# Optimization experiments

Measured on AMD Instinct MI355X. Metric: run time of the kernel, lower is better.

## Reference

```python
"""One inference step of a 1-layer hybrid streaming encoder with parallel head groups.

Each layer: RMSNorm -> one combined input projection whose columns are split between
(A) multi-scale retention (8 heads, per-head decay, chunkwise-recurrent form, per-token causal)
and (B) differential attention (4 heads, two softmax maps per head, learned lambda, block-causal
chunk mask, partial rotary on the first quarter of each q/k component). Each branch is
multiplied by its own SiLU gate; the branch outputs are concatenated and sent through one
output projection; plain residual add. A final RMSNorm closes the trunk.

Inputs:
  x_prompt   (BATCH, SEQ, D_MODEL)          first chunks of new streams, positions 0..SEQ-1
  x_sample   (DEC_BATCH, DEC_SEQ, D_MODEL)  next frames of running streams, positions PAST_LEN..
  cache_k    (DEPTH, DEC_BATCH, PAST_LEN, DIFF_HEADS, DIFF_DV)  rotated keys (2 x DIFF_DK per head)
  cache_v    (DEPTH, DEC_BATCH, PAST_LEN, DIFF_HEADS, DIFF_DV)  values
  state_ret  (DEPTH, DEC_BATCH, RET_HEADS, RET_DK, RET_DV)      retention state
  weights: norm_g (DEPTH, D_MODEL), w_in (DEPTH, D_MODEL, IN_WIDTH), w_out (DEPTH, MIX_WIDTH, D_MODEL),
           ret_norm_g (DEPTH, RET_WIDTH), diff_norm_g (DEPTH, DIFF_DV),
           lam_q1/lam_k1/lam_q2/lam_k2 (DEPTH, DIFF_DK), final_norm_g (D_MODEL,)
Returns (y_prompt, y_sample, state_ret_prompt, state_ret_sample, k_prompt, v_prompt, k_sample, v_sample):
  y_prompt          (BATCH, SEQ, D_MODEL)
  y_sample          (DEC_BATCH, DEC_SEQ, D_MODEL)
  state_ret_prompt  (DEPTH, BATCH, RET_HEADS, RET_DK, RET_DV)
  state_ret_sample  (DEPTH, DEC_BATCH, RET_HEADS, RET_DK, RET_DV)
  k_prompt, v_prompt (DEPTH, BATCH, SEQ, DIFF_HEADS, DIFF_DV)
  k_sample, v_sample (DEPTH, DEC_BATCH, DEC_SEQ, DIFF_HEADS, DIFF_DV)
"""
import math
import jax, jax.numpy as jnp
from jax import lax

D_MODEL = 1024
BATCH = 4
SEQ = 8192
DEPTH = 1
DEC_BATCH = 32
DEC_SEQ = 64
PAST_LEN = 1024

CHUNK = 64
RET_HEADS = 8
RET_DK = 64
RET_DV = 64
RET_QK = RET_HEADS * RET_DK
RET_WIDTH = RET_HEADS * RET_DV
RET_THETA = 10000.0
DIFF_HEADS = 4
DIFF_DK = 64
DIFF_DV = 2 * DIFF_DK
DIFF_QK = DIFF_HEADS * 2 * DIFF_DK
DIFF_WIDTH = DIFF_HEADS * DIFF_DV
ROPE_THETA = 500000.0
ROPE_DIM = DIFF_DK // 4
MIX_WIDTH = RET_WIDTH + DIFF_WIDTH
Q_BLOCK = 128
EPS = 1e-6
NEG_BIG = -1e30
IN_SIZES = (RET_QK, RET_QK, RET_WIDTH, RET_WIDTH, DIFF_QK, DIFF_QK, DIFF_WIDTH, DIFF_WIDTH)
IN_SPLITS = tuple(sum(IN_SIZES[:i + 1]) for i in range(len(IN_SIZES) - 1))
IN_WIDTH = sum(IN_SIZES)


def rmsnorm(x, g):
    xf = x.astype(jnp.float32)
    y = xf * lax.rsqrt(jnp.mean(xf * xf, axis=-1, keepdims=True) + EPS)
    return (y * g.astype(jnp.float32)).astype(x.dtype)


def rotary_tables(pos, dim, theta):
    inv_freq = 1.0 / (theta ** (jnp.arange(0, dim, 2, dtype=jnp.float32) / dim))
    ang = pos[:, None] * inv_freq[None, :]
    return jnp.cos(ang), jnp.sin(ang)


def rotate_half(x, cos, sin):
    half = x.shape[-1] // 2
    x1, x2 = x[..., :half], x[..., half:]
    cos = cos.astype(x.dtype)
    sin = sin.astype(x.dtype)
    return jnp.concatenate([x1 * cos - x2 * sin, x2 * cos + x1 * sin], axis=-1)


def retention_log_decay():
    return jnp.log1p(-jnp.exp2(-5.0 - jnp.arange(RET_HEADS, dtype=jnp.float32)))


def branch_inputs(x, norm_g, w_in, pos):
    b, l, _ = x.shape
    h = rmsnorm(x, norm_g)
    z = jnp.einsum('bld,de->ble', h, w_in)
    rq, rk, rv, rg, dq, dk, dv, dg = jnp.split(z, IN_SPLITS, axis=-1)
    rcos, rsin = rotary_tables(pos, RET_DK, RET_THETA)
    rcos, rsin = rcos[None, :, None, :], rsin[None, :, None, :]
    rq = rotate_half(rq.reshape(b, l, RET_HEADS, RET_DK), rcos, rsin)
    rk = rotate_half(rk.reshape(b, l, RET_HEADS, RET_DK), rcos, rsin) * (RET_DK ** -0.5)
    rv = rv.reshape(b, l, RET_HEADS, RET_DV)
    dcos, dsin = rotary_tables(pos, ROPE_DIM, ROPE_THETA)
    dcos, dsin = dcos[None, :, None, None, :], dsin[None, :, None, None, :]

    def partial_rope(t):
        t = t.reshape(b, l, DIFF_HEADS, 2, DIFF_DK)
        return jnp.concatenate([rotate_half(t[..., :ROPE_DIM], dcos, dsin), t[..., ROPE_DIM:]], axis=-1)

    dq = partial_rope(dq)
    dk = partial_rope(dk)
    dv = dv.reshape(b, l, DIFF_HEADS, DIFF_DV)
    return rq, rk, rv, rg, dq, dk, dv, dg


def retention_block(q, k, v, s, log_g):
    '''One block of retention, per-token causal. q,k (b,L,H,dk), v (b,L,H,dv), s (b,H,dk,dv).'''
    q = q.astype(jnp.float32)
    k = k.astype(jnp.float32)
    v = v.astype(jnp.float32)
    s = s.astype(jnp.float32)
    l = q.shape[1]
    idx = jnp.arange(l, dtype=jnp.float32)
    rel = idx[:, None] - idx[None, :]
    decay = jnp.where((rel >= 0)[None], jnp.exp(log_g[:, None, None] * jnp.maximum(rel, 0.0)[None]), 0.0)
    scores = jnp.einsum('bqhd,bkhd->bhqk', q, k) * decay[None]
    inner = jnp.einsum('bhqk,bkhe->bqhe', scores, v)
    q_decay = jnp.exp(log_g[None, :] * (idx[:, None] + 1.0))
    cross = jnp.einsum('bqhd,bhde->bqhe', q, s) * q_decay[None, :, :, None]
    k_decay = jnp.exp(log_g[None, :] * (l - 1.0 - idx[:, None]))
    s_new = (jnp.exp(log_g * l)[None, :, None, None] * s
             + jnp.einsum('bkhd,bkhe->bhde', k * k_decay[None, :, :, None], v))
    return inner + cross, s_new


def retention_prompt(q, k, v, log_g):
    b, l = q.shape[0], q.shape[1]
    nc = l // CHUNK

    def to_blocks(t):
        return t.reshape(b, nc, CHUNK, RET_HEADS, t.shape[-1]).swapaxes(0, 1)

    s0 = jnp.zeros((b, RET_HEADS, RET_DK, RET_DV), jnp.float32)

    def step(s, blk):
        qc, kc, vc = blk
        o, s = retention_block(qc, kc, vc, s, log_g)
        return s, o

    s, o = lax.scan(step, s0, (to_blocks(q), to_blocks(k), to_blocks(v)))
    return o.swapaxes(0, 1).reshape(b, l, RET_HEADS, RET_DV), s


def diff_attend(q, k, v, lam, mask):
    '''q (b,Lq,H,2,dk), k (b,Lk,H,2,dk), v (b,Lk,H,dv); mask (Lq,Lk) or None (all visible).'''
    logits = jnp.einsum('bqhcd,bkhcd->bhcqk', q, k, preferred_element_type=jnp.float32) * (DIFF_DK ** -0.5)
    if mask is not None:
        logits = jnp.where(mask, logits, NEG_BIG)
    p = jax.nn.softmax(logits, axis=-1)
    w = p[:, :, 0] - lam * p[:, :, 1]
    o = jnp.einsum('bhqk,bkhe->bqhe', w, v.astype(jnp.float32))
    return o.astype(v.dtype)


def diff_attention_prompt(q, k, v, lam):
    b, l = q.shape[0], q.shape[1]
    nb = l // Q_BLOCK
    q_blocks = q.reshape(b, nb, Q_BLOCK, DIFF_HEADS, 2, DIFF_DK).swapaxes(0, 1)
    key_chunk = jnp.arange(l) // CHUNK

    def one_block(args):
        q_blk, blk = args
        q_chunk = (blk * Q_BLOCK + jnp.arange(Q_BLOCK)) // CHUNK
        mask = key_chunk[None, :] <= q_chunk[:, None]
        return diff_attend(q_blk, k, v, lam, mask)

    o = lax.map(one_block, (q_blocks, jnp.arange(nb)))
    return o.swapaxes(0, 1).reshape(b, l, DIFF_HEADS, DIFF_DV)


def merge_branches(ret_o, ret_g, diff_o, diff_g, ret_norm_g, diff_norm_g, lambda_init, w_out):
    b, l = ret_o.shape[0], ret_o.shape[1]
    ret = rmsnorm(ret_o, ret_norm_g.reshape(RET_HEADS, RET_DV)).reshape(b, l, RET_WIDTH)
    dif = (rmsnorm(diff_o, diff_norm_g) * (1.0 - lambda_init)).reshape(b, l, DIFF_WIDTH)
    mixed = jnp.concatenate([jax.nn.silu(ret_g) * ret, jax.nn.silu(diff_g) * dif], axis=-1)
    return jnp.einsum('ble,ed->bld', mixed, w_out)


def setup_inputs(seed: int = 0) -> dict:
    key = jax.random.key(seed)
    ks = jax.random.split(key, 15)
    f32 = jnp.float32
    nrm = jax.random.normal
    return {
        'x_prompt': nrm(ks[0], (BATCH, SEQ, D_MODEL), f32),
        'x_sample': nrm(ks[1], (DEC_BATCH, DEC_SEQ, D_MODEL), f32),
        'cache_k': nrm(ks[2], (DEPTH, DEC_BATCH, PAST_LEN, DIFF_HEADS, DIFF_DV), f32),
        'cache_v': nrm(ks[3], (DEPTH, DEC_BATCH, PAST_LEN, DIFF_HEADS, DIFF_DV), f32),
        'state_ret': nrm(ks[4], (DEPTH, DEC_BATCH, RET_HEADS, RET_DK, RET_DV), f32),
        'norm_g': 1.0 + 0.02 * nrm(ks[5], (DEPTH, D_MODEL), f32),
        'w_in': nrm(ks[6], (DEPTH, D_MODEL, IN_WIDTH), f32) * (D_MODEL ** -0.5),
        'w_out': nrm(ks[7], (DEPTH, MIX_WIDTH, D_MODEL), f32) * (MIX_WIDTH ** -0.5),
        'ret_norm_g': 1.0 + 0.02 * nrm(ks[8], (DEPTH, RET_WIDTH), f32),
        'diff_norm_g': 1.0 + 0.02 * nrm(ks[9], (DEPTH, DIFF_DV), f32),
        'lam_q1': 0.1 * nrm(ks[10], (DEPTH, DIFF_DK), f32),
        'lam_k1': 0.1 * nrm(ks[11], (DEPTH, DIFF_DK), f32),
        'lam_q2': 0.1 * nrm(ks[12], (DEPTH, DIFF_DK), f32),
        'lam_k2': 0.1 * nrm(ks[13], (DEPTH, DIFF_DK), f32),
        'final_norm_g': 1.0 + 0.02 * nrm(ks[14], (D_MODEL,), f32),
    }


def reference(x_prompt, x_sample, cache_k, cache_v, state_ret, norm_g, w_in, w_out, ret_norm_g,
              diff_norm_g, lam_q1, lam_k1, lam_q2, lam_k2, final_norm_g):
    past = cache_k.shape[2]
    pos_p = jnp.arange(x_prompt.shape[1], dtype=jnp.float32)
    pos_s = past + jnp.arange(x_sample.shape[1], dtype=jnp.float32)
    log_g = retention_log_decay()
    xp, xs = x_prompt, x_sample
    bp, lp = xp.shape[0], xp.shape[1]
    bs = xs.shape[0]
    ret_p, ret_s, kp, vp, ks_new, vs_new = [], [], [], [], [], []
    for layer in range(DEPTH):
        lambda_init = 0.8 - 0.6 * math.exp(-0.3 * layer)
        lam = (jnp.exp(jnp.sum(lam_q1[layer].astype(jnp.float32) * lam_k1[layer].astype(jnp.float32)))
               - jnp.exp(jnp.sum(lam_q2[layer].astype(jnp.float32) * lam_k2[layer].astype(jnp.float32)))
               + lambda_init)
        rq, rk, rv, rg, dq, dk, dv, dg = branch_inputs(xp, norm_g[layer], w_in[layer], pos_p)
        ro, rs = retention_prompt(rq, rk, rv, log_g)
        do = diff_attention_prompt(dq, dk, dv, lam)
        xp = xp + merge_branches(ro.astype(xp.dtype), rg, do, dg, ret_norm_g[layer], diff_norm_g[layer],
                                 lambda_init, w_out[layer])
        ret_p.append(rs)
        kp.append(dk.reshape(bp, lp, DIFF_HEADS, DIFF_DV))
        vp.append(dv)
        srq, srk, srv, srg, sdq, sdk, sdv, sdg = branch_inputs(xs, norm_g[layer], w_in[layer], pos_s)
        sro, sst = retention_block(srq, srk, srv, state_ret[layer], log_g)
        k_all = jnp.concatenate(
            [cache_k[layer].reshape(bs, past, DIFF_HEADS, 2, DIFF_DK).astype(sdk.dtype), sdk], axis=1)
        v_all = jnp.concatenate([cache_v[layer].astype(sdv.dtype), sdv], axis=1)
        sdo = diff_attend(sdq, k_all, v_all, lam, None)
        xs = xs + merge_branches(sro.astype(xs.dtype), srg, sdo, sdg, ret_norm_g[layer], diff_norm_g[layer],
                                 lambda_init, w_out[layer])
        ret_s.append(sst)
        ks_new.append(sdk.reshape(bs, xs.shape[1], DIFF_HEADS, DIFF_DV))
        vs_new.append(sdv)
    y_prompt = rmsnorm(xp, final_norm_g)
    y_sample = rmsnorm(xs, final_norm_g)
    return (y_prompt, y_sample, jnp.stack(ret_p), jnp.stack(ret_s), jnp.stack(kp), jnp.stack(vp),
            jnp.stack(ks_new), jnp.stack(vs_new))
```

## Files before the change

kernel.hip:

```cpp
#include <hip/hip_runtime.h>
#include <hip/hip_cooperative_groups.h>
#include <cstdio>
#include <cstdint>
namespace cg = cooperative_groups;

#ifndef REP1
#define REP1 1
#endif
#ifndef REP3
#define REP3 1
#endif
#ifndef REP5
#define REP5 1
#endif
#ifndef REP0
#define REP0 1
#endif
#ifndef MULTI_LAUNCH
#define MULTI_LAUNCH 0
#endif

typedef unsigned short u16;
typedef short bf16x8 __attribute__((ext_vector_type(8)));
typedef float f32x4 __attribute__((ext_vector_type(4)));
// ... 154 lines not shown
        f32x4 v[2][4]; float ss[2] = {0.f, 0.f};
#pragma unroll
        for (int q = 0; q < 2; ++q) { const int rw = row + q; const float* src = rw < TP ? p.x_p + (size_t)rw * D : p.x_s + (size_t)(rw - TP) * D;
#pragma unroll
            for (int i = 0; i < 4; ++i) v[q][i] = __builtin_nontemporal_load((const f32x4*)(src + (lane + 64 * i) * 4)); }
        f32x4 g[4];
#pragma unroll
        for (int i = 0; i < 4; ++i) g[i] = *(const f32x4*)(p.norm_g + (lane + 64 * i) * 4);
#pragma unroll
        for (int q = 0; q < 2; ++q) {
#pragma unroll
            for (int i = 0; i < 4; ++i) ss[q] += v[q][i].x * v[q][i].x + v[q][i].y * v[q][i].y + v[q][i].z * v[q][i].z + v[q][i].w * v[q][i].w;
#pragma unroll
            for (int o = 32; o >= 1; o >>= 1) ss[q] += __shfl_xor(ss[q], o);
            const float rstd = rsqrtf(ss[q] * (1.f / 1024.f) + EPS);
#pragma unroll
            for (int i = 0; i < 4; ++i) {
                u32x2 w; w.x = pk2(v[q][i].x * rstd * g[i].x, v[q][i].y * rstd * g[i].y); w.y = pk2(v[q][i].z * rstd * g[i].z, v[q][i].w * rstd * g[i].w);
                *(u32x2*)(p.H + (size_t)(row + q) * D + (lane + 64 * i) * 4) = w;
            }
        }
    }
    float* tile0 = (float*)smem; float* tile1 = tile0 + 64 * 65;
    for (int t = bid; t < 1280; t += 2 * nb) {
        const bool two = t + nb < 1280;
        const TJob j0 = tjob(p, t), j1 = tjob(p, two ? t + nb : t);
        f32x4 v0[4], v1[4];
        tr_load(j0, v0, tid); if (two) tr_load(j1, v1, tid);
        __syncthreads();
        tr_put(v0, tile0, tid); if (two) tr_put(v1, tile1, tid);
        __syncthreads();
        tr_store(j0, tile0, tid); if (two) tr_store(j1, tile1, tid);
    }
    for (int i = bid * 256 + tid; i < 8192 * 40; i += nb * 256) {
        const int pos = i / 40, f = i % 40;
        const float inv = f < 32 ? exp2f(-13.287712379549449f * (float)f * (1.f / 32.f)) : exp2f(-18.931568569324174f * (float)(f - 32) * (1.f / 8.f));
        const float ang = (float)pos * inv;
        const double rev = (double)ang * 0.15915494309189535; const float fr = (float)(rev - rint(rev));
        const float sn = __builtin_amdgcn_sinf(fr), cs = __builtin_amdgcn_cosf(fr);
        if (f < 32) { p.cosR[pos * 32 + f] = cs; p.sinR[pos * 32 + f] = sn; } else { p.cosD[pos * 8 + f - 32] = cs; p.sinD[pos * 8 + f - 32] = sn; }
    }
}

DI void stage_store(float* stg, const float (&v0)[16], const float (&v1)[16], u16* base, size_t ld, int lane, bool nt = true) {
    const int r = lane & 31, h = lane >> 5;
#pragma unroll
    for (int i = 0; i < 16; ++i) { stg[crow(i, h) * 68 + r] = v0[i]; stg[crow(i, h) * 68 + 32 + r] = v1[i]; }
    __builtin_amdgcn_wave_barrier();
#pragma unroll
    for (int j = 0; j < 4; ++j) {
        const int row = (lane >> 3) + 8 * j, ch = lane & 7;
        const f32x4 x = *(const f32x4*)(stg + row * 68 + ch * 8), y = *(const f32x4*)(stg + row * 68 + ch * 8 + 4);
        u32x4 w; w.x = pk2(x.x, x.y); w.y = pk2(x.z, x.w); w.z = pk2(y.x, y.y); w.w = pk2(y.z, y.w);
        if (nt) __builtin_nontemporal_store(w, (u32x4*)(base + (size_t)row * ld + ch * 8));
        else *(u32x4*)(base + (size_t)row * ld + ch * 8) = w;
    }
    __builtin_amdgcn_wave_barrier();
}
DI void store_tr(u16* tb, const float (&v0)[16], const float (&v1)[16], int r, int h, bool nt = true) {
#pragma unroll
    for (int G = 0; G < 2; ++G) {
        u32x4 w0, w1;
        w0.x = pk2(v0[8 * G + 0], v0[8 * G + 1]); w0.y = pk2(v0[8 * G + 2], v0[8 * G + 3]); w0.z = pk2(v0[8 * G + 4], v0[8 * G + 5]); w0.w = pk2(v0[8 * G + 6], v0[8 * G + 7]);
        w1.x = pk2(v1[8 * G + 0], v1[8 * G + 1]); w1.y = pk2(v1[8 * G + 2], v1[8 * G + 3]); w1.z = pk2(v1[8 * G + 4], v1[8 * G + 5]); w1.w = pk2(v1[8 * G + 6], v1[8 * G + 7]);
        if (nt) { __builtin_nontemporal_store(w0, (u32x4*)(tb + (size_t)r * 64 + 16 * G + 8 * h)); __builtin_nontemporal_store(w1, (u32x4*)(tb + (size_t)(32 + r) * 64 + 16 * G + 8 * h)); }
        else { *(u32x4*)(tb + (size_t)r * 64 + 16 * G + 8 * h) = w0; *(u32x4*)(tb + (size_t)(32 + r) * 64 + 16 * G + 8 * h) = w1; }
    }
}
template <int MI> DI void p1_epilogue(const Params& p, const f32x16 (&acc)[MI][2], int mt, int nt, int wm, int wn, int lane, float* stg) {
    const int r = lane & 31, h = lane >> 5;
    const int seg = nt >> 2;
    const int cseg0 = (nt & 3) * 128 + wn * 64;
#pragma unroll
    for (int mi = 0; mi < MI; ++mi) {
        const int tok0 = mt * (64 * MI) + wm * (32 * MI) + mi * 32;
        const bool samp = tok0 >= TP;
        int bseq, t0;
        if (!samp) { bseq = tok0 >> 13; t0 = tok0 & 8191; } else { const int st = tok0 - TP; bseq = st >> 6; t0 = st & 63; }
        const int pos0 = samp ? PAST + t0 : t0;
        float v0[16], v1[16];
        if (seg == 0 || seg == 1) {
            const int head = cseg0 >> 6;
            const float sc = seg == 0 ? 1.f : 0.125f;
#pragma unroll
            for (int i = 0; i < 16; ++i) {
                const int pos = pos0 + crow(i, h);
                const float c = p.cosR[pos * 32 + r], s = p.sinR[pos * 32 + r];
                const float a0 = acc[mi][0][i], a1 = acc[mi][1][i];
                v0[i] = (a0 * c - a1 * s) * sc; v1[i] = (a1 * c + a0 * s) * sc;
            }
            stage_store(stg, v0, v1, (seg == 0 ? p.RQ : p.RK) + (size_t)tok0 * 512 + cseg0, 512, lane);
            if (seg == 1) {
                const float lg = log2_gamma(head);
                u16* tb = (samp ? p.RKtd + TR_S_OFF + (size_t)(bseq * 8 + head) * 4096 : p.RKtd + ((size_t)(bseq * 8 + head) * 128 + (t0 >> 6)) * 4096) + (t0 & 63);
#pragma unroll
                for (int i = 0; i < 16; ++i) { const float dc = __builtin_amdgcn_exp2f(lg * (float)(63 - ((t0 + crow(i, h)) & 63))); v0[i] *= dc; v1[i] *= dc; }
                store_tr(tb, v0, v1, r, h);
            }
        } else if (seg == 2) {
            const int head = cseg0 >> 6;
            u16* tb = (samp ? p.RVt + TR_S_OFF + (size_t)(bseq * 8 + head) * 4096 : p.RVt + ((size_t)(bseq * 8 + head) * 128 + (t0 >> 6)) * 4096) + (t0 & 63);
#pragma unroll
            for (int i = 0; i < 16; ++i) { v0[i] = acc[mi][0][i]; v1[i] = acc[mi][1][i]; }
            store_tr(tb, v0, v1, r, h);
        } else if (seg == 3 || seg == 7) {
#pragma unroll
            for (int i = 0; i < 16; ++i) { v0[i] = silu(acc[mi][0][i]); v1[i] = silu(acc[mi][1][i]); }
            stage_store(stg, v0, v1, (seg == 3 ? p.RG : p.DG) + (size_t)tok0 * 512 + cseg0, 512, lane);
        } else if (seg == 4 || seg == 5) {
#pragma unroll
            for (int i = 0; i < 16; ++i) {
                const int pos = pos0 + crow(i, h);
                const float v = acc[mi][0][i], pr = __shfl_xor(v, 8);
                const float c = p.cosD[pos * 8 + (r & 7)], s = p.sinD[pos * 8 + (r & 7)];
                v0[i] = r < 8 ? v * c - pr * s : (r < 16 ? v * c + pr * s : v); v1[i] = acc[mi][1][i];
            }
            if (seg == 4) {
#pragma unroll
                for (int i = 0; i < 16; ++i) { v0[i] *= QSCALE; v1[i] *= QSCALE; }
                stage_store(stg, v0, v1, p.DQ + (size_t)tok0 * 512 + cseg0, 512, lane);
            } else {
                float* ko = (samp ? p.out + O_KS + (size_t)(tok0 - TP) * 512 : p.out + O_KP + (size_t)tok0 * 512) + cseg0 + r;
                const int head4 = cseg0 >> 7, colh = cseg0 & 127;
                u16* kb = (samp ? p.SK + ((size_t)(bseq * 4 + head4) * 17 + 16) * 8192 : p.DKp + ((size_t)(bseq * 4 + head4) * 128 + (t0 >> 6)) * 8192) + (t0 & 63) * 128 + colh;
#pragma unroll
                for (int i = 0; i < 16; ++i) { const size_t ro = (size_t)crow(i, h) * 512; __builtin_nontemporal_store(v0[i], ko + ro); __builtin_nontemporal_store(v1[i], ko + ro + 32); }
                stage_store(stg, v0, v1, kb, 128, lane, false);
            }
        } else {
            float* vo = (samp ? p.out + O_VS + (size_t)(tok0 - TP) * 512 : p.out + O_VP + (size_t)tok0 * 512) + cseg0 + r;
            const int head4 = cseg0 >> 7, dv0 = cseg0 & 127;
            u16* tb = (samp ? p.SVt + ((size_t)(bseq * 4 + head4) * 17 + 16) * 8192 : p.DVtp + ((size_t)(bseq * 4 + head4) * 128 + (t0 >> 6)) * 8192) + dv0 * 64 + (t0 & 63);
#pragma unroll
            for (int i = 0; i < 16; ++i) { v0[i] = acc[mi][0][i]; v1[i] = acc[mi][1][i]; const size_t ro = (size_t)crow(i, h) * 512; __builtin_nontemporal_store(v0[i], vo + ro); __builtin_nontemporal_store(v1[i], vo + ro + 32); }
            store_tr(tb, v0, v1, r, h, false);
        }
    }
}

template <int MI> DI void gemm_issue0(const u16* __restrict__ Ag, const u16* __restrict__ Bg, u32x4 (&ra)[MI], u32x4 (&rb)[2], int tid) {
    const int lrow = tid >> 2, lch = tid & 3;
    const u16* ag = Ag + (size_t)lrow * 1024 + lch * 8; const u16* bg = Bg + (size_t)lrow * 1024 + lch * 8;
#pragma unroll
    for (int i = 0; i < MI; ++i) ra[i] = *(const u32x4*)(ag + (size_t)i * 64 * 1024);
#pragma unroll
    for (int i = 0; i < 2; ++i) rb[i] = *(const u32x4*)(bg + (size_t)i * 64 * 1024);
}
template <int MI, bool PRE = false> DI void gemm_core(const u16* __restrict__ Ag, const u16* __restrict__ Bg, u16* smem16, f32x16 (&acc)[MI][2], int tid, u32x4 (&ra)[MI], u32x4 (&rb)[2]) {
    constexpr int AST = 64 * MI * 40, STAGE = AST + 128 * 40;
    const int lane = tid & 63, wid = tid >> 6, r = lane & 31, h = lane >> 5, wm = wid >> 1, wn = wid & 1, lrow = tid >> 2, lch = tid & 3;
    const u16* ag = Ag + (size_t)lrow * 1024 + lch * 8; const u16* bg = Bg + (size_t)lrow * 1024 + lch * 8;
    const int wofs = lrow * 40 + lch * 8;
    const int afo = (32 * MI * wm + r) * 40 + 8 * h, bfo = AST + (64 * wn + r) * 40 + 8 * h;
#pragma unroll
    for (int a = 0; a < MI; ++a) { acc[a][0] = zero16(); acc[a][1] = zero16(); }
    if (!PRE) {
#pragma unroll
        for (int i = 0; i < MI; ++i) ra[i] = *(const u32x4*)(ag + (size_t)i * 64 * 1024);
#pragma unroll
        for (int i = 0; i < 2; ++i) rb[i] = *(const u32x4*)(bg + (size_t)i * 64 * 1024);
    }
    __syncthreads();
#pragma unroll
    for (int i = 0; i < MI; ++i) *(u32x4*)(smem16 + wofs + i * 64 * 40) = ra[i];
#pragma unroll
    for (int i = 0; i < 2; ++i) *(u32x4*)(smem16 + AST + wofs + i * 64 * 40) = rb[i];
#pragma unroll
    for (int i = 0; i < MI; ++i) ra[i] = *(const u32x4*)(ag + (size_t)i * 64 * 1024 + 32);
#pragma unroll
    for (int i = 0; i < 2; ++i) rb[i] = *(const u32x4*)(bg + (size_t)i * 64 * 1024 + 32);
    __syncthreads();
    for (int kt = 0; kt < 32; ++kt) {
        const u16* cur = smem16 + (kt & 1) * STAGE;
        u16* nxt = smem16 + ((kt & 1) ^ 1) * STAGE;
        bf16x8 a0[MI], b0[2], a1[MI], b1[2];
#pragma unroll
        for (int mi = 0; mi < MI; ++mi) a0[mi] = *(const bf16x8*)(cur + afo + mi * 32 * 40);
#pragma unroll
        for (int ni = 0; ni < 2; ++ni) b0[ni] = *(const bf16x8*)(cur + bfo + ni * 32 * 40);
        __builtin_amdgcn_sched_barrier(0);
        if (kt < 31) {
#pragma unroll
            for (int i = 0; i < MI; ++i) *(u32x4*)(nxt + wofs + i * 64 * 40) = ra[i];
#pragma unroll
            for (int i = 0; i < 2; ++i) *(u32x4*)(nxt + AST + wofs + i * 64 * 40) = rb[i];
            if (kt < 30) {
#pragma unroll
                for (int i = 0; i < MI; ++i) ra[i] = *(const u32x4*)(ag + (size_t)i * 64 * 1024 + (kt + 2) * 32);
#pragma unroll
                for (int i = 0; i < 2; ++i) rb[i] = *(const u32x4*)(bg + (size_t)i * 64 * 1024 + (kt + 2) * 32);
            }
        }
#pragma unroll
        for (int mi = 0; mi < MI; ++mi) a1[mi] = *(const bf16x8*)(cur + afo + mi * 32 * 40 + 16);
#pragma unroll
        for (int ni = 0; ni < 2; ++ni) b1[ni] = *(const bf16x8*)(cur + bfo + ni * 32 * 40 + 16);
        __builtin_amdgcn_sched_barrier(0);
#pragma unroll
        for (int mi = 0; mi < MI; ++mi) { acc[mi][0] = MFMA32(a0[mi], b0[0], acc[mi][0]); acc[mi][1] = MFMA32(a0[mi], b0[1], acc[mi][1]); }
#pragma unroll
        for (int mi = 0; mi < MI; ++mi) { acc[mi][0] = MFMA32(a1[mi], b1[0], acc[mi][0]); acc[mi][1] = MFMA32(a1[mi], b1[1], acc[mi][1]); }
        __syncthreads();
    }
}

DI void p1_map(int tile, int& mt, int& nt) {
    mt = tile >> 5; nt = tile & 31;
    if (tile < 4096 && (gridDim.x & 511) == 0) {
        const int rnd = tile >> 9, b = tile & 511, x = b & 7, idx = b >> 3;
        mt = rnd * 16 + 4 * (x >> 1) + (idx >> 4); nt = 16 * (x & 1) + (idx & 15);
    }
}
__device__ void p1_gemm(const Params& p, unsigned char* smem) {
    u32x4 ra[4], rb[2];
    if ((int)blockIdx.x < 136 * 32 * REP1) { int mt0, nt0; p1_map((int)blockIdx.x % (136 * 32), mt0, nt0); gemm_issue0<4>(p.H + (size_t)mt0 * 256 * 1024, p.WtIn + (size_t)nt0 * 128 * 1024, ra, rb, threadIdx.x); }
    for (int tile_ = blockIdx.x; tile_ < 136 * 32 * REP1; tile_ += gridDim.x) {
        int tid = threadIdx.x; asm volatile("" : "+v"(tid));
        int mt, nt; p1_map(tile_ % (136 * 32), mt, nt);
        f32x16 acc[4][2];
        gemm_core<4, true>(p.H + (size_t)mt * 256 * 1024, p.WtIn + (size_t)nt * 128 * 1024, (u16*)smem, acc, tid, ra, rb);
        if (tile_ + (int)gridDim.x < 136 * 32 * REP1) { int mt2, nt2; p1_map((tile_ + (int)gridDim.x) % (136 * 32), mt2, nt2); gemm_issue0<4>(p.H + (size_t)mt2 * 256 * 1024, p.WtIn + (size_t)nt2 * 128 * 1024, ra, rb, tid); }
        __syncthreads();
        p1_epilogue<4>(p, acc, mt, nt, (tid >> 6) >> 1, (tid >> 6) & 1, tid & 63, (float*)smem + (tid >> 6) * (32 * 68));
    }
    {
        int tid = threadIdx.x; asm volatile("" : "+v"(tid));
        int* s_item = (int*)(smem + 73728);
        float* tile0 = (float*)smem; float* tile1 = tile0 + 64 * 65;
        for (;;) {
            __syncthreads();
            if (tid == 0) *s_item = (int)atomicAdd(p.ctr + 8 * 32, 1u);
            __syncthreads();
            const int j = __builtin_amdgcn_readfirstlane(*s_item);
            if (j >= 4096) break;
            if (j < 2048) {
                const TJob j0 = tjob(p, 1280 + 2 * j), j1 = tjob(p, 1280 + 2 * j + 1);
                f32x4 v0[4], v1[4];
                tr_load(j0, v0, tid); tr_load(j1, v1, tid);
                tr_put(v0, tile0, tid); tr_put(v1, tile1, tid);
                __syncthreads();
                tr_store(j0, tile0, tid); tr_store(j1, tile1, tid);
            } else {
                const size_t base = (size_t)(j - 2048) * 2048;
                f32x4 v[8];
#pragma unroll
                for (int q = 0; q < 8; ++q) v[q] = __builtin_nontemporal_load((const f32x4*)(p.cache_k + (base + tid + 256 * q) * 4));
#pragma unroll
                for (int q = 0; q < 8; ++q) {
                    const size_t i = base + tid + 256 * q, row = i >> 7; const int c4 = (int)(i & 127), sb = (int)(row >> 10), t = (int)(row & 1023);
                    u32x2 w; w.x = pk2(v[q].x, v[q].y); w.y = pk2(v[q].z, v[q].w);
                    *(u32x2*)(p.SK + ((size_t)(sb * 4 + (c4 >> 5)) * 17 + (t >> 6)) * 8192 + (t & 63) * 128 + (c4 & 31) * 4) = w;
                }
            }
        }
    }
}

constexpr int KV_STAGE = 2 * 128 * 72;
__device__ void attn_unit(const Params& p, unsigned char* smem, const u16* __restrict__ qptr, const u16* __restrict__ kptr, const u16* __restrict__ vtptr,
                          int ntiles, int tok0, int head) {
    u16* sKV = (u16*)smem;
    int tid = threadIdx.x; asm volatile("" : "+v"(tid)); const int lane = tid & 63, wid = tid >> 6, r = lane & 31, h = lane >> 5, c = wid & 1, rg = wid >> 1;
    bf16x8 qf[4];
#pragma unroll
    for (int ks = 0; ks < 4; ++ks) qf[ks] = *(const bf16x8*)(qptr + (size_t)(32 * rg + r) * 512 + c * 64 + 16 * ks + 8 * h);
    f32x16 O[4];
#pragma unroll
    for (int i = 0; i < 4; ++i) O[i] = zero16();
    float m = -1e30f, l = 0.f;
    const int kkey = tid >> 4, kcc = tid & 15;
    const int vdv = tid >> 3, vch = tid & 7;
    const u16* kg = kptr + tid * 8;
    const u16* vg = vtptr + tid * 8;
    const int klo = ((kcc >> 3) * 64 + kkey) * 72 + (kcc & 7) * 8;
    const int vlo = 128 * 72 + vdv * 72 + vch * 8;
    const int kfo = (c * 64 + r) * 72 + 8 * h;
    const int vfo = 128 * 72 + r * 72 + 8 * h;
    u32x4 rk[4], rv[4];
#pragma unroll
    for (int i = 0; i < 4; ++i) { rk[i] = *(const u32x4*)(kg + i * 2048); rv[i] = *(const u32x4*)(vg + i * 2048); }
    __syncthreads();
#pragma unroll
    for (int i = 0; i < 4; ++i) { *(u32x4*)(sKV + klo + i * 16 * 72) = rk[i]; *(u32x4*)(sKV + vlo + i * 32 * 72) = rv[i]; }
    if (ntiles > 1) {
#pragma unroll
        for (int i = 0; i < 4; ++i) { rk[i] = *(const u32x4*)(kg + 8192 + i * 2048); rv[i] = *(const u32x4*)(vg + 8192 + i * 2048); }
    }
    __syncthreads();
    for (int kt = 0; kt < ntiles; ++kt) {
        const u16* cur = sKV + (kt & 1) * KV_STAGE;
        u16* nxt = sKV + ((kt & 1) ^ 1) * KV_STAGE;
        bf16x8 kf[2][4];
#pragma unroll
        for (int ks = 0; ks < 4; ++ks) { kf[0][ks] = *(const bf16x8*)(cur + kfo + 16 * ks); kf[1][ks] = *(const bf16x8*)(cur + kfo + 32 * 72 + 16 * ks); }
        __builtin_amdgcn_sched_barrier(0);
        f32x16 S0 = zero16(), S1 = zero16();
#pragma unroll
        for (int ks = 0; ks < 4; ++ks) { S0 = MFMA32(kf[0][ks], qf[ks], S0); S1 = MFMA32(kf[1][ks], qf[ks], S1); __builtin_amdgcn_sched_barrier(0); }
        bf16x8 va[4][2];
#pragma unroll
        for (int d = 0; d < 4; ++d)
#pragma unroll
            for (int q = 0; q < 2; ++q) va[d][q] = *(const bf16x8*)(cur + vfo + d * 32 * 72 + 16 * q);
        if (kt + 1 < ntiles) {
// ... 172 lines not shown
            f32x16 in = zero16(), cr = zero16();
            const u16* vr = vt + (size_t)(32 * d + r) * 64;
            in = MFMA32(*(const bf16x8*)(vr), p00, in);
            in = MFMA32(*(const bf16x8*)(vr + 16), p01, in);
            if (hf) { in = MFMA32(*(const bf16x8*)(vr + 32), p10, in); in = MFMA32(*(const bf16x8*)(vr + 48), p11, in); }
#pragma unroll
            for (int ks = 0; ks < 4; ++ks) cr = MFMA32(*(const bf16x8*)(sp + (32 * d + r) * 64 + 16 * ks), qf[ks], cr);
#pragma unroll
            for (int i = 0; i < 16; ++i) { const float v = in[i] + cr[i] * qd; o[d][i] = v; ss += v * v; }
            __builtin_amdgcn_sched_barrier(0);
        }
        ss += __shfl_xor(ss, 32);
        const float rstd = rsqrtf(ss * (1.f / 64.f) + EPS);
#pragma unroll
        for (int d = 0; d < 2; ++d)
#pragma unroll
            for (int g = 0; g < 4; ++g) {
                const int dv0 = 32 * d + 8 * g + 4 * h;
                const u32x2 gt = *(const u32x2*)(p.RG + (size_t)(tok0 + r) * 512 + hd * 64 + dv0);
                const f32x4 gn = *(const f32x4*)(p.ret_norm_g + hd * 64 + dv0);
                u32x2 w;
                w.x = pk2(o[d][4 * g + 0] * rstd * gn.x * bf2f(gt.x & 0xffffu), o[d][4 * g + 1] * rstd * gn.y * bf2f(gt.x >> 16));
                w.y = pk2(o[d][4 * g + 2] * rstd * gn.z * bf2f(gt.y & 0xffffu), o[d][4 * g + 3] * rstd * gn.w * bf2f(gt.y >> 16));
                *(u32x2*)(p.MIX + (size_t)(tok0 + r) * 1024 + hd * 64 + dv0) = w;
            }
    }
}


constexpr int XQ_ITEMS = 4 + 32 + 256 + 16 + 256 + 16;
DI void wait_done(const Params& p, int idx, int tid) {
    if (tid == 0) {
        unsigned sp = 0;
        while (__hip_atomic_load(p.done + idx, __ATOMIC_RELAXED, __HIP_MEMORY_SCOPE_AGENT) < 4u) { __builtin_amdgcn_s_sleep(2); if (++sp > (1u << 22)) break; }
        __builtin_amdgcn_fence(__ATOMIC_ACQUIRE, "agent");
        asm volatile("s_waitcnt vmcnt(0)" ::: "memory");
    }
    __syncthreads();
}
__device__ void p2_mix(const Params& p, unsigned char* smem) {
    int* s_item = (int*)(smem + 73728);
    int tid = threadIdx.x; asm volatile("" : "+v"(tid));
    const int xcc = (int)(xb_xcc_id() & 7u);
    for (int q = 0; q < 8; ++q) {
        const int x = (xcc + q) & 7;
        while (true) {
            __syncthreads();
            if (tid == 0) *s_item = (int)atomicAdd(p.ctr + x * 32, 1u);
            __syncthreads();
            const int it = __builtin_amdgcn_readfirstlane(*s_item);
            if (it >= XQ_ITEMS) break;
            int kind, arg;
            if (it < 4) { kind = 0; arg = it; }
            else if (it < 36) { kind = 4; arg = it - 4; }
            else if (it < 228) { kind = 1; arg = it - 36; }
            else if (it < 244) { kind = 2; arg = it - 228; }
            else if (it < 564) { const int g = (it - 244) / 10, e = (it - 244) % 10; if (e < 2) { kind = 1; arg = 192 + 2 * g + e; } else { kind = 3; arg = 8 * g + (e - 2); } }
            else { kind = 3; arg = 256 + (it - 564); }
            if (kind == 0) { const int s = 4 * x + arg; ret_scan_item(p, s >> 3, s & 7); }
            else if (kind == 4) { const int k = 32 * x + arg; ret_scan_item(p, 4 + (k >> 3), k & 7); }
            else if (kind == 1) {
                const int k = arg, j = 127 - (k >> 1), bh = 2 * x + (k & 1), b = bh >> 2, hh = bh & 3;
                const int tok0 = b * 8192 + j * 64;
                attn_unit(p, smem, p.DQ + (size_t)tok0 * 512 + hh * 128, p.DKp + (size_t)(bh * 128) * 8192, p.DVtp + (size_t)(bh * 128) * 8192, j + 1, tok0, hh);
            } else if (kind == 2) {
                const int k = 16 * x + arg, sb = k >> 2, hh = k & 3;
                const int tok0 = TP + sb * 64;
                attn_unit(p, smem, p.DQ + (size_t)tok0 * 512 + hh * 128, p.SK + (size_t)(k * 17) * 8192, p.SVt + (size_t)(k * 17) * 8192, 17, tok0, hh);
            } else if (arg < 256) {
                const int b = x >> 1, hh = x & 1;
                wait_done(p, b * 2 + hh, tid);
                p3_tile(p, b * 256 + arg, hh);
            } else {
                const int k = arg - 256, sb = 4 * x + (k >> 2), hf = (k >> 1) & 1, hh = k & 1;
                wait_done(p, (4 + sb) * 2 + hh, tid);
                p3_tile(p, 1024 + sb * 2 + hf, hh);
            }
        }
    }
}

template <int MI> DI void p5_tile(const Params& p, unsigned char* smem, int row0, int nt, int tid) {
    f32x16 acc[MI][2];
    u32x4 ra_[MI], rb_[2];
    gemm_core<MI>(p.MIX + (size_t)row0 * 1024, p.WtOut + (size_t)nt * 128 * 1024, (u16*)smem, acc, tid, ra_, rb_);
    const int lane = tid & 63, wid = tid >> 6, r = lane & 31, h = lane >> 5, wm = wid >> 1, wn = wid & 1;
    float* red = (float*)smem;
    __syncthreads();
#pragma unroll
    for (int mi = 0; mi < MI; ++mi) {
        const int rl = wm * 32 * MI + mi * 32, tok0 = row0 + rl;
        const float* xb = (tok0 < TP ? p.x_p + (size_t)tok0 * D : p.x_s + (size_t)(tok0 - TP) * D) + nt * 128 + wn * 64 + r;
        float* yb = p.out + O_Y + (size_t)tok0 * D + nt * 128 + wn * 64 + r;
#pragma unroll
        for (int i = 0; i < 16; ++i) {
            const size_t ro = (size_t)crow(i, h) * D;
            const float v0 = acc[mi][0][i] + __builtin_nontemporal_load(xb + ro), v1 = acc[mi][1][i] + __builtin_nontemporal_load(xb + ro + 32);
            yb[ro] = v0; yb[ro + 32] = v1;
            float s = v0 * v0 + v1 * v1;
#pragma unroll
            for (int o = 1; o <= 16; o <<= 1) s += __shfl_xor(s, o);
            if (r == 0) red[wn * 64 * MI + rl + crow(i, h)] = s;
        }
    }
    __syncthreads();
    if (tid < 64 * MI) unsafeAtomicAdd(p.rowss + row0 + tid, red[tid] + red[64 * MI + tid]);
}
__device__ void p5_gemm(const Params& p, unsigned char* smem) {
    for (int tile_ = blockIdx.x; tile_ < (1024 + 256) * REP5; tile_ += gridDim.x) {
        int tid = threadIdx.x; asm volatile("" : "+v"(tid));
        const int tile = tile_ % (1024 + 256);
        if (tile < 1024) p5_tile<4>(p, smem, (tile >> 3) * 256, tile & 7, tid);
        else { const int t = tile - 1024; p5_tile<1>(p, smem, TP + (t >> 3) * 64, t & 7, tid); }
    }
}

__device__ void p6_norm(const Params& p) {
    const int tid = threadIdx.x, lane = tid & 63, wid = tid >> 6;
    f32x4 g[4];
#pragma unroll
    for (int i = 0; i < 4; ++i) g[i] = *(const f32x4*)(p.final_g + (lane + 64 * i) * 4);
    for (int row = (blockIdx.x * 4 + wid) * 2; row < T; row += gridDim.x * 8) {
        f32x4 v[2][4];
#pragma unroll
        for (int q = 0; q < 2; ++q)
#pragma unroll
            for (int i = 0; i < 4; ++i) v[q][i] = __builtin_nontemporal_load((const f32x4*)(p.out + O_Y + (size_t)(row + q) * D + (lane + 64 * i) * 4));
#pragma unroll
        for (int q = 0; q < 2; ++q) {
            const float rs = rsqrtf(p.rowss[row + q] * (1.f / 1024.f) + EPS);
#pragma unroll
            for (int i = 0; i < 4; ++i) { f32x4 o = v[q][i] * g[i] * rs; __builtin_nontemporal_store(o, (f32x4*)(p.out + O_Y + (size_t)(row + q) * D + (lane + 64 * i) * 4)); }
        }
    }
}

#define SMEM_DECL __shared__ __attribute__((aligned(16))) unsigned char smem[LDS_BYTES]
#if MULTI_LAUNCH
__global__ void __launch_bounds__(NTHREADS, 2) k_p0(Params p) { SMEM_DECL; p0_prep(p, smem); }
__global__ void __launch_bounds__(NTHREADS, 2) k_p1(Params p) { SMEM_DECL; p1_gemm(p, smem); }
__global__ void __launch_bounds__(NTHREADS, 2) k_p2(Params p) { SMEM_DECL; p2_mix(p, smem); }
__global__ void __launch_bounds__(NTHREADS, 2) k_p5(Params p) { SMEM_DECL; p5_gemm(p, smem); }
__global__ void __launch_bounds__(NTHREADS, 2) k_p6(Params p) { p6_norm(p); }
#else
__global__ void __launch_bounds__(NTHREADS, 2) fwd_megakernel(Params p) {
    SMEM_DECL;
    __shared__ uint4 xb_words;
    cg::grid_group grid = cg::this_grid();
    if (p.never) grid.sync();
    if (threadIdx.x == 0) xb_words = make_uint4(0u, 0u, 0u, 0u);
    __syncthreads();
    const XcdBarrier xb = xcd_barrier_post(p.bar, (volatile LAS unsigned*)&xb_words);
#pragma nounroll
    for (int rep = 0; rep < REP0; ++rep) p0_prep(p, smem);
    xcd_barrier(xb);
    p1_gemm(p, smem);
    xcd_barrier(xb);
    p2_mix(p, smem);
    xcd_barrier(xb);
    p5_gemm(p, smem);
    xcd_barrier(xb);
    p6_norm(p);
}
#endif

extern "C" void kernel_launch(void* const* d_in, const int* in_sizes, int n_in, void* d_out, int out_size, void* d_ws, size_t ws_size, hipStream_t stream) {
    Params p{};
    p.x_p = (const float*)d_in[0]; p.x_s = (const float*)d_in[1]; p.cache_k = (const float*)d_in[2]; p.cache_v = (const float*)d_in[3]; p.state_ret = (const float*)d_in[4];
// ... 37 lines not shown
```

Before: 1.394 ms.

## Compute rotary cos/sin by angle-addition recurrence and drop cross-tile operand prefetch

Replaces per-row cos/sin table gathers in the input-projection epilogue with a base load plus rotation by precomputed step-1 and step-8 angle factors, reducing global loads per fragment. Also removes the prefetch of the next tile's GEMM operands issued before the epilogue, simplifying gemm_core and lowering register pressure. The recurrence introduces small accumulated float rounding error. Dropping the prefetch may expose load latency at tile starts.

Result: no change. 1.374 ms (-1.4%).

```diff
diff --git a/kernel.hip b/kernel.hip
--- a/kernel.hip
+++ b/kernel.hip
@@ -260,12 +260,22 @@
         if (seg == 0 || seg == 1) {
             const int head = cseg0 >> 6;
             const float sc = seg == 0 ? 1.f : 0.125f;
-#pragma unroll
-            for (int i = 0; i < 16; ++i) {
-                const int pos = pos0 + crow(i, h);
-                const float c = p.cosR[pos * 32 + r], s = p.sinR[pos * 32 + r];
-                const float a0 = acc[mi][0][i], a1 = acc[mi][1][i];
-                v0[i] = (a0 * c - a1 * s) * sc; v1[i] = (a1 * c + a0 * s) * sc;
+            {
+                const int pb = pos0 + 4 * h;
+                float cg = p.cosR[pb * 32 + r], sg = p.sinR[pb * 32 + r];
+                const float c1 = p.cosR[32 + r], s1 = p.sinR[32 + r], c8 = p.cosR[256 + r], s8 = p.sinR[256 + r];
+#pragma unroll
+                for (int g = 0; g < 4; ++g) {
+                    float c = cg, s = sg;
+#pragma unroll
+                    for (int b = 0; b < 4; ++b) {
+                        const int i = 4 * g + b;
+                        const float a0 = acc[mi][0][i], a1 = acc[mi][1][i];
+                        v0[i] = (a0 * c - a1 * s) * sc; v1[i] = (a1 * c + a0 * s) * sc;
+                        const float cn = c * c1 - s * s1, sn = s * c1 + c * s1; c = cn; s = sn;
+                    }
+                    const float cn = cg * c8 - sg * s8, sn = sg * c8 + cg * s8; cg = cn; sg = sn;
+                }
             }
             stage_store(stg, v0, v1, (seg == 0 ? p.RQ : p.RK) + (size_t)tok0 * 512 + cseg0, 512, lane);
             if (seg == 1) {
@@ -286,12 +296,22 @@
             for (int i = 0; i < 16; ++i) { v0[i] = silu(acc[mi][0][i]); v1[i] = silu(acc[mi][1][i]); }
             stage_store(stg, v0, v1, (seg == 3 ? p.RG : p.DG) + (size_t)tok0 * 512 + cseg0, 512, lane);
         } else if (seg == 4 || seg == 5) {
-#pragma unroll
-            for (int i = 0; i < 16; ++i) {
-                const int pos = pos0 + crow(i, h);
-                const float v = acc[mi][0][i], pr = __shfl_xor(v, 8);
-                const float c = p.cosD[pos * 8 + (r & 7)], s = p.sinD[pos * 8 + (r & 7)];
-                v0[i] = r < 8 ? v * c - pr * s : (r < 16 ? v * c + pr * s : v); v1[i] = acc[mi][1][i];
+            {
+                const int pb = pos0 + 4 * h, f = r & 7;
+                float cg = p.cosD[pb * 8 + f], sg = p.sinD[pb * 8 + f];
+                const float c1 = p.cosD[8 + f], s1 = p.sinD[8 + f], c8 = p.cosD[64 + f], s8 = p.sinD[64 + f];
+#pragma unroll
+                for (int g = 0; g < 4; ++g) {
+                    float c = cg, s = sg;
+#pragma unroll
+                    for (int b = 0; b < 4; ++b) {
+                        const int i = 4 * g + b;
+                        const float v = acc[mi][0][i], pr = __shfl_xor(v, 8);
+                        v0[i] = r < 8 ? v * c - pr * s : (r < 16 ? v * c + pr * s : v); v1[i] = acc[mi][1][i];
+                        const float cn = c * c1 - s * s1, sn = s * c1 + c * s1; c = cn; s = sn;
+                    }
+                    const float cn = cg * c8 - sg * s8, sn = sg * c8 + cg * s8; cg = cn; sg = sn;
+                }
             }
             if (seg == 4) {
 #pragma unroll
@@ -316,15 +336,7 @@
     }
 }
 
-template <int MI> DI void gemm_issue0(const u16* __restrict__ Ag, const u16* __restrict__ Bg, u32x4 (&ra)[MI], u32x4 (&rb)[2], int tid) {
-    const int lrow = tid >> 2, lch = tid & 3;
-    const u16* ag = Ag + (size_t)lrow * 1024 + lch * 8; const u16* bg = Bg + (size_t)lrow * 1024 + lch * 8;
-#pragma unroll
-    for (int i = 0; i < MI; ++i) ra[i] = *(const u32x4*)(ag + (size_t)i * 64 * 1024);
-#pragma unroll
-    for (int i = 0; i < 2; ++i) rb[i] = *(const u32x4*)(bg + (size_t)i * 64 * 1024);
-}
-template <int MI, bool PRE = false> DI void gemm_core(const u16* __restrict__ Ag, const u16* __restrict__ Bg, u16* smem16, f32x16 (&acc)[MI][2], int tid, u32x4 (&ra)[MI], u32x4 (&rb)[2]) {
+template <int MI> DI void gemm_core(const u16* __restrict__ Ag, const u16* __restrict__ Bg, u16* smem16, f32x16 (&acc)[MI][2], int tid) {
     constexpr int AST = 64 * MI * 40, STAGE = AST + 128 * 40;
     const int lane = tid & 63, wid = tid >> 6, r = lane & 31, h = lane >> 5, wm = wid >> 1, wn = wid & 1, lrow = tid >> 2, lch = tid & 3;
     const u16* ag = Ag + (size_t)lrow * 1024 + lch * 8; const u16* bg = Bg + (size_t)lrow * 1024 + lch * 8;
@@ -332,12 +344,11 @@
     const int afo = (32 * MI * wm + r) * 40 + 8 * h, bfo = AST + (64 * wn + r) * 40 + 8 * h;
 #pragma unroll
     for (int a = 0; a < MI; ++a) { acc[a][0] = zero16(); acc[a][1] = zero16(); }
-    if (!PRE) {
-#pragma unroll
-        for (int i = 0; i < MI; ++i) ra[i] = *(const u32x4*)(ag + (size_t)i * 64 * 1024);
-#pragma unroll
-        for (int i = 0; i < 2; ++i) rb[i] = *(const u32x4*)(bg + (size_t)i * 64 * 1024);
-    }
+    u32x4 ra[MI], rb[2];
+#pragma unroll
+    for (int i = 0; i < MI; ++i) ra[i] = *(const u32x4*)(ag + (size_t)i * 64 * 1024);
+#pragma unroll
+    for (int i = 0; i < 2; ++i) rb[i] = *(const u32x4*)(bg + (size_t)i * 64 * 1024);
     __syncthreads();
 #pragma unroll
     for (int i = 0; i < MI; ++i) *(u32x4*)(smem16 + wofs + i * 64 * 40) = ra[i];
@@ -382,22 +393,17 @@
     }
 }
 
-DI void p1_map(int tile, int& mt, int& nt) {
-    mt = tile >> 5; nt = tile & 31;
-    if (tile < 4096 && (gridDim.x & 511) == 0) {
-        const int rnd = tile >> 9, b = tile & 511, x = b & 7, idx = b >> 3;
-        mt = rnd * 16 + 4 * (x >> 1) + (idx >> 4); nt = 16 * (x & 1) + (idx & 15);
-    }
-}
 __device__ void p1_gemm(const Params& p, unsigned char* smem) {
-    u32x4 ra[4], rb[2];
-    if ((int)blockIdx.x < 136 * 32 * REP1) { int mt0, nt0; p1_map((int)blockIdx.x % (136 * 32), mt0, nt0); gemm_issue0<4>(p.H + (size_t)mt0 * 256 * 1024, p.WtIn + (size_t)nt0 * 128 * 1024, ra, rb, threadIdx.x); }
     for (int tile_ = blockIdx.x; tile_ < 136 * 32 * REP1; tile_ += gridDim.x) {
         int tid = threadIdx.x; asm volatile("" : "+v"(tid));
-        int mt, nt; p1_map(tile_ % (136 * 32), mt, nt);
+        const int tile = tile_ % (136 * 32);
+        int mt = tile >> 5, nt = tile & 31;
+        if (tile < 4096 && (gridDim.x & 511) == 0) {
+            const int rnd = tile >> 9, b = tile & 511, x = b & 7, idx = b >> 3;
+            mt = rnd * 16 + 4 * (x >> 1) + (idx >> 4); nt = 16 * (x & 1) + (idx & 15);
+        }
         f32x16 acc[4][2];
-        gemm_core<4, true>(p.H + (size_t)mt * 256 * 1024, p.WtIn + (size_t)nt * 128 * 1024, (u16*)smem, acc, tid, ra, rb);
-        if (tile_ + (int)gridDim.x < 136 * 32 * REP1) { int mt2, nt2; p1_map((tile_ + (int)gridDim.x) % (136 * 32), mt2, nt2); gemm_issue0<4>(p.H + (size_t)mt2 * 256 * 1024, p.WtIn + (size_t)nt2 * 128 * 1024, ra, rb, tid); }
+        gemm_core<4>(p.H + (size_t)mt * 256 * 1024, p.WtIn + (size_t)nt * 128 * 1024, (u16*)smem, acc, tid);
         __syncthreads();
         p1_epilogue<4>(p, acc, mt, nt, (tid >> 6) >> 1, (tid >> 6) & 1, tid & 63, (float*)smem + (tid >> 6) * (32 * 68));
     }
@@ -736,8 +742,7 @@
 
 template <int MI> DI void p5_tile(const Params& p, unsigned char* smem, int row0, int nt, int tid) {
     f32x16 acc[MI][2];
-    u32x4 ra_[MI], rb_[2];
-    gemm_core<MI>(p.MIX + (size_t)row0 * 1024, p.WtOut + (size_t)nt * 128 * 1024, (u16*)smem, acc, tid, ra_, rb_);
+    gemm_core<MI>(p.MIX + (size_t)row0 * 1024, p.WtOut + (size_t)nt * 128 * 1024, (u16*)smem, acc, tid);
     const int lane = tid & 63, wid = tid >> 6, r = lane & 31, h = lane >> 5, wm = wid >> 1, wn = wid & 1;
     float* red = (float*)smem;
     __syncthreads();
```
